# Kernel tuning notes

Hardware: AMD Instinct MI355X
Metric: run time of the kernel (lower is better)

The kernel has to match this reference:

```python
"""Hybrid decoder trunk: DEPTH post-norm (DeepNorm) layers with adaLN conditioning.

Each layer applies two conditioned sub-layers:
  1. a parallel-branch token mixer (Griffin/Hawk-style gated merge) with
     A) causal sliding-window grouped-query attention (window 128) with learned
        per-head attention sinks, ALiBi distance penalty, in banded blocks;
     B) causal dilated sliding-window attention (LongNet mixture of dilations),
        head groups (128,1),(512,4),(2048,16), keys gathered by stride, group
        outputs mixed by their softmax denominators;
     both branches read one combined input projection, are lifted to D_MODEL,
     merged by per-channel sigmoid gates and passed through one output projection;
  2. a dense SwiGLU FFN.
  x <- LayerNorm(alpha * x + gate_c * sublayer(x * (1 + scale_c) + shift_c)).

Inputs: x (BATCH, SEQ, D_MODEL), c (BATCH, D_MODEL), per-layer parameters stacked
over a leading DEPTH axis. Output: (BATCH, SEQ, D_MODEL).
"""
import jax, jax.numpy as jnp
from jax import lax
import numpy as np

D_MODEL = 1024
BATCH = 2
SEQ = 16384
DEPTH = 4

HEAD_DIM = 64
A_Q_HEADS = 8
A_KV_HEADS = 2
A_WINDOW = 128
B_GROUPS = ((128, 1), (512, 4), (2048, 16))
B_HEADS_PER_GROUP = 4
B_HEADS = B_HEADS_PER_GROUP * len(B_GROUPS)
N_ATTN_HEADS = A_Q_HEADS + B_HEADS
BLOCK = 128
A_Q_W = A_Q_HEADS * HEAD_DIM
A_KV_W = A_KV_HEADS * HEAD_DIM
B_W = B_HEADS * HEAD_DIM
B_OUT_W = B_HEADS_PER_GROUP * HEAD_DIM
IN_SPLITS = (A_Q_W, A_KV_W, A_KV_W, B_W, B_W, B_W, D_MODEL, D_MODEL)
IN_W = sum(IN_SPLITS)
D_FF = ((8 * D_MODEL + 3 * 256 - 1) // (3 * 256)) * 256
DN_ALPHA = (2 * DEPTH) ** 0.25
DN_BETA = (8 * DEPTH) ** -0.25
LN_EPS = 1e-5
NEG_INF = -1e30


def layer_norm(x, g, b):
    xf = x.astype(jnp.float32)
    mu = xf.mean(-1, keepdims=True)
    var = jnp.square(xf - mu).mean(-1, keepdims=True)
    y = (xf - mu) * lax.rsqrt(var + LN_EPS)
    return (y * g.astype(jnp.float32) + b.astype(jnp.float32)).astype(x.dtype)


def alibi_slopes(n):
    return jnp.exp2(-8.0 * jnp.arange(1, n + 1, dtype=jnp.float32) / n)


def banded_attention(q, k, v, slopes, max_dist, stride, sinks=None):
    """Causal banded attention: query t sees keys s with 0 <= t-s <= max_dist.
    q: (b, L, H, dh); k, v: (b, L, Hkv, dh); slopes: (H,); ALiBi penalty uses the
    real token distance (t-s)*stride. Optional per-head sink logits (H,) join the
    softmax denominator. Returns o (b, L, H, dh) and log-denominator lse (b, L, H)."""
    bt, L, H, dh = q.shape
    hkv = k.shape[2]
    G = H // hkv
    nb = -(-L // BLOCK)
    Lp = nb * BLOCK
    q = jnp.pad(q, ((0, 0), (0, Lp - L), (0, 0), (0, 0)))
    kv_pad = ((0, 0), (BLOCK, Lp - L), (0, 0), (0, 0))
    k = jnp.pad(k, kv_pad).reshape(bt, nb + 1, BLOCK, hkv, dh)
    v = jnp.pad(v, kv_pad).reshape(bt, nb + 1, BLOCK, hkv, dh)
    kw = jnp.concatenate([k[:, :-1], k[:, 1:]], axis=2)
    vw = jnp.concatenate([v[:, :-1], v[:, 1:]], axis=2)
    qb = q.reshape(bt, nb, BLOCK, hkv, G, dh)
    s = jnp.einsum('bnqhgd,bnshd->bnhgqs', qb, kw,
                   preferred_element_type=jnp.float32) * (dh ** -0.5)
    qi = jnp.arange(BLOCK)[:, None]
    sj = jnp.arange(2 * BLOCK)[None, :]
    dist = qi + BLOCK - sj
    kpos = jnp.arange(nb)[:, None] * BLOCK + jnp.arange(2 * BLOCK)[None, :] - BLOCK
    valid = ((dist >= 0) & (dist <= max_dist))[None] & (kpos >= 0)[:, None, :]
    bias = -(slopes.astype(jnp.float32).reshape(hkv, G, 1, 1)
             * (dist * stride).astype(jnp.float32))
    s = jnp.where(valid[None, :, None, None], s + bias, NEG_INF)
    m = s.max(-1)
    if sinks is not None:
        sink = sinks.astype(jnp.float32).reshape(1, 1, hkv, G, 1)
        m = jnp.maximum(m, sink)
    e = jnp.exp(s - m[..., None])
    den = e.sum(-1)
    if sinks is not None:
        den = den + jnp.exp(sink - m)
    lse = m + jnp.log(den)
    p = (e / den[..., None]).astype(v.dtype)
    o = jnp.einsum('bnhgqs,bnshd->bnqhgd', p, vw).reshape(bt, Lp, H, dh)[:, :L]
    lse = lse.transpose(0, 1, 4, 2, 3).reshape(bt, Lp, H)[:, :L]
    return o, lse


def dilated_group(q, k, v, slopes, window, dilation):
    """Query t attends to t, t-d, t-2d, ... down to t-window (keys gathered by
    stride d): fold the sequence into d residue classes, then band of window/d."""
    b, S, h, dh = q.shape
    n = S // dilation

    def fold(t):
        return t.reshape(b, n, dilation, h, dh).transpose(0, 2, 1, 3, 4).reshape(b * dilation, n, h, dh)

    o, lse = banded_attention(fold(q), fold(k), fold(v), slopes, window // dilation, dilation)
    o = o.reshape(b, dilation, n, h, dh).transpose(0, 2, 1, 3, 4).reshape(b, S, h, dh)
    lse = lse.reshape(b, dilation, n, h).transpose(0, 2, 1, 3).reshape(b, S, h)
    return o, lse


def token_mixer(u, w_in, sinks, w_a, w_b, w_o):
    b, S, _ = u.shape
    idx = list(np.cumsum(IN_SPLITS)[:-1])
    qa, ka, va, qb, kb, vb, ga, gb = jnp.split(u @ w_in, idx, axis=-1)
    slopes = alibi_slopes(N_ATTN_HEADS)
    ya, _ = banded_attention(qa.reshape(b, S, A_Q_HEADS, HEAD_DIM),
                             ka.reshape(b, S, A_KV_HEADS, HEAD_DIM),
                             va.reshape(b, S, A_KV_HEADS, HEAD_DIM),
                             slopes[:A_Q_HEADS], A_WINDOW - 1, 1, sinks)
    ya = ya.reshape(b, S, A_Q_W)
    gshape = (b, S, len(B_GROUPS), B_HEADS_PER_GROUP, HEAD_DIM)
    qb, kb, vb = qb.reshape(gshape), kb.reshape(gshape), vb.reshape(gshape)
    outs, lses = [], []
    for g, (window, dilation) in enumerate(B_GROUPS):
        lo = A_Q_HEADS + g * B_HEADS_PER_GROUP
        o, l = dilated_group(qb[:, :, g], kb[:, :, g], vb[:, :, g],
                             slopes[lo:lo + B_HEADS_PER_GROUP], window, dilation)
        outs.append(o)
        lses.append(l)
    wts = jax.nn.softmax(jnp.stack(lses), axis=0)
    yb = (jnp.stack(outs) * wts[..., None].astype(u.dtype)).sum(0).reshape(b, S, B_OUT_W)
    merged = jax.nn.sigmoid(ga) * (ya @ w_a) + jax.nn.sigmoid(gb) * (yb @ w_b)
    return merged @ w_o


def swiglu(u, w_gate, w_up, w_down):
    return (jax.nn.silu(u @ w_gate) * (u @ w_up)) @ w_down


def setup_inputs(seed: int = 0) -> dict:
    key = jax.random.key(seed)
    ks = jax.random.split(key, 20)
    nrm = lambda k, shape, s: jax.random.normal(k, shape, jnp.float32) * s
    L, D = DEPTH, D_MODEL
    return {
        "x": nrm(ks[0], (BATCH, SEQ, D), 1.0),
        "c": nrm(ks[1], (BATCH, D), 1.0),
        "w_ada": nrm(ks[2], (L, D, 6 * D), 0.5 * D ** -0.5),
        "b_ada": nrm(ks[3], (L, 6 * D), 0.02),
        "w_in": nrm(ks[4], (L, D, IN_W), D ** -0.5),
        "sinks": nrm(ks[5], (L, A_Q_HEADS), 0.5),
        "w_a": nrm(ks[6], (L, A_Q_W, D), A_Q_W ** -0.5),
        "w_b": nrm(ks[7], (L, B_OUT_W, D), B_OUT_W ** -0.5),
        "w_o": nrm(ks[8], (L, D, D), DN_BETA * D ** -0.5),
        "ln1_g": 1.0 + nrm(ks[9], (L, D), 0.02),
        "ln1_b": nrm(ks[10], (L, D), 0.02),
        "w_gate": nrm(ks[11], (L, D, D_FF), D ** -0.5),
        "w_up": nrm(ks[12], (L, D, D_FF), D ** -0.5),
        "w_down": nrm(ks[13], (L, D_FF, D), DN_BETA * D_FF ** -0.5),
        "ln2_g": 1.0 + nrm(ks[14], (L, D), 0.02),
        "ln2_b": nrm(ks[15], (L, D), 0.02),
    }


def reference(x, c, w_ada, b_ada, w_in, sinks, w_a, w_b, w_o, ln1_g, ln1_b,
              w_gate, w_up, w_down, ln2_g, ln2_b):
    sc = jax.nn.silu(c)
    for l in range(DEPTH):
        mod = (sc @ w_ada[l] + b_ada[l])[:, None, :]
        sh1, s1, g1, sh2, s2, g2 = jnp.split(mod, 6, axis=-1)
        u = x * (1 + s1) + sh1
        x = layer_norm(DN_ALPHA * x + g1 * token_mixer(u, w_in[l], sinks[l], w_a[l], w_b[l], w_o[l]),
                       ln1_g[l], ln1_b[l])
        u = x * (1 + s2) + sh2
        x = layer_norm(DN_ALPHA * x + g2 * swiglu(u, w_gate[l], w_up[l], w_down[l]),
                       ln2_g[l], ln2_b[l])
    return x
```

## Files before the change

### kernel.hip

```cpp
#include <hip/hip_runtime.h>
#include <hip/hip_cooperative_groups.h>
#include <cstdio>
#include <cstdint>
namespace cg = cooperative_groups;

constexpr int BATCH = 2, SEQ = 16384, DM = 1024, DEPTH = 4, NTOK = BATCH * SEQ;
constexpr int INW = 5120, DFF = 2816, NGU = 2 * DFF;
constexpr int QA_OFF = 0, KA_OFF = 512, VA_OFF = 640, QB_OFF = 768, KB_OFF = 1536, VB_OFF = 2304, GA_OFF = 3072, GB_OFF = 4096;
constexpr float LN_EPS = 1e-5f;
constexpr float DN_ALPHA = 1.681792830507429f;
constexpr float LOG2E = 1.4426950408889634f;
constexpr float QSCALE = 0.125f * LOG2E;

namespace pg8 {
#define PG8_LAS __attribute__((address_space(3)))
typedef unsigned short bf16_t;
typedef short bf16x8 __attribute__((ext_vector_type(8)));
typedef float f32x4 __attribute__((ext_vector_type(4)));
typedef unsigned u32x4 __attribute__((ext_vector_type(4)));
constexpr int BM = 256, BK = 64, HALF = 128, HTB = HALF * BK * 2  , STAGE_BYTES = 8 * HTB, NXCD = 8, WGM = 8;

__host__ __device__ __forceinline__ int lds_byte(int r, int c) { const int st = (r >> 4) * 2 + (c >> 5), rr = r & 15, cc = c & 31, ob = rr * 64 + cc * 2; return st * 1024 + (ob ^ (((ob >> 9) & 1) << 5)); }
__host__ __device__ __forceinline__ void stage_rc(int b, int& R, int& C) { const int st = b / 1024, sb = b % 1024, swz = sb ^ (((sb >> 9) & 1) << 5); R = (st >> 1) * 16 + swz / 64; C = (st & 1) * 32 + (swz % 64) / 2; }
__host__ __device__ __forceinline__ int perm32(int rho) { const int n = rho >> 4, i = rho & 15; return 8 * (i >> 2) + 4 * n + (i & 3); }

struct Unit { int pm, pn; };
struct Gemm { const bf16_t* A; const bf16_t* Bt; int M, N, K; };

struct StaticOrder {
    int nM, nN, nwg, G, c;
    __host__ __device__ void init(int M, int N, int G_, int c_) { nM = M / BM; nN = N / BM; nwg = nM * nN; G = G_; c = c_; }
    __host__ __device__ bool next(int i, Unit& u) const {
        const long L = (long)i * G + c; if (L >= nwg) return false;
        int wgid = (int)L; { const int q = nwg / NXCD, r = nwg % NXCD, xcd = wgid % NXCD, off = wgid / NXCD; wgid = (xcd < r ? xcd * (q + 1) : r * (q + 1) + (xcd - r) * q) + off; }
        const int nig = WGM * nN, gid = wgid / nig, fm = gid * WGM, gsz = (nM - fm) < WGM ? (nM - fm) : WGM;
        u.pm = fm + ((wgid % nig) % gsz); u.pn = (wgid % nig) / gsz; return true;
    }
    __device__ __forceinline__ void a_ready(const Unit&) const {}
    __device__ __forceinline__ void done(const Unit&) const {}
};

__device__ __forceinline__ unsigned cvt_pk_bf16(float lo, float hi) { unsigned r; asm volatile("v_cvt_pk_bf16_f32 %0, %1, %2" : "=v"(r) : "v"(lo), "v"(hi)); return r; }
__device__ __forceinline__ float bf_lo(unsigned w) { return __uint_as_float(w << 16); }
__device__ __forceinline__ float bf_hi(unsigned w) { return __uint_as_float(w & 0xffff0000u); }
__device__ __forceinline__ float fast_sigmoid(float v) { return __builtin_amdgcn_rcpf(1.0f + __builtin_amdgcn_exp2f(-v * 1.4426950408889634f)); }

struct EpiIn {
    static constexpr bool PERM = true, AFTER_DRAIN = false;
    bf16_t* O; float qscale;
    __device__ __forceinline__ void operator()(const f32x4 (&acc)[2][2][4][2], const Unit& u, int wr, int wc, int fr, int fq) const {
        const int row0 = u.pm * BM + wr * 64 + fr, col0 = u.pn * BM + wc * 32 + 8 * fq;
        const int mode = (u.pn <= 1 || (u.pn >= 3 && u.pn <= 5)) ? 1 : (u.pn >= 12 ? 2 : 0);
#pragma unroll
        for (int ai = 0; ai < 2; ++ai)
#pragma unroll
            for (int m = 0; m < 4; ++m) { bf16_t* rowp = O + (size_t)(row0 + ai * HALF + m * 16) * 5120 + col0;
#pragma unroll
                for (int bj = 0; bj < 2; ++bj) { f32x4 v0 = acc[ai][bj][m][0], v1 = acc[ai][bj][m][1];
                    if (mode == 1) { v0 = v0 * qscale; v1 = v1 * qscale; }
                    else if (mode == 2) {
#pragma unroll
                        for (int e = 0; e < 4; ++e) { v0[e] = fast_sigmoid(v0[e]); v1[e] = fast_sigmoid(v1[e]); } }
                    u32x4 w; w.x = cvt_pk_bf16(v0[0], v0[1]); w.y = cvt_pk_bf16(v0[2], v0[3]); w.z = cvt_pk_bf16(v1[0], v1[1]); w.w = cvt_pk_bf16(v1[2], v1[3]);
                    *(u32x4*)(rowp + bj * HALF) = w; } }
    }
};
template <bool ACCUM> struct EpiGate {
    static constexpr bool PERM = true, AFTER_DRAIN = false;
    bf16_t* O; const bf16_t* G; int goff;
    __device__ __forceinline__ void operator()(const f32x4 (&acc)[2][2][4][2], const Unit& u, int wr, int wc, int fr, int fq) const {
        const int row0 = u.pm * BM + wr * 64 + fr, col0 = u.pn * BM + wc * 32 + 8 * fq;
#pragma unroll
        for (int ai = 0; ai < 2; ++ai)
#pragma unroll
            for (int m = 0; m < 4; ++m) { const size_t row = (size_t)(row0 + ai * HALF + m * 16); bf16_t* rowp = O + row * 1024 + col0; const bf16_t* gp = G + row * 5120 + goff + col0;
#pragma unroll
                for (int bj = 0; bj < 2; ++bj) { const f32x4 v0 = acc[ai][bj][m][0], v1 = acc[ai][bj][m][1];
                    const u32x4 g = *(const u32x4*)(gp + bj * HALF);
                    float o[8];
                    o[0] = bf_lo(g.x) * v0[0]; o[1] = bf_hi(g.x) * v0[1]; o[2] = bf_lo(g.y) * v0[2]; o[3] = bf_hi(g.y) * v0[3];
                    o[4] = bf_lo(g.z) * v1[0]; o[5] = bf_hi(g.z) * v1[1]; o[6] = bf_lo(g.w) * v1[2]; o[7] = bf_hi(g.w) * v1[3];
                    if (ACCUM) { const u32x4 p = *(const u32x4*)(rowp + bj * HALF);
                        o[0] += bf_lo(p.x); o[1] += bf_hi(p.x); o[2] += bf_lo(p.y); o[3] += bf_hi(p.y); o[4] += bf_lo(p.z); o[5] += bf_hi(p.z); o[6] += bf_lo(p.w); o[7] += bf_hi(p.w); }
                    u32x4 w; w.x = cvt_pk_bf16(o[0], o[1]); w.y = cvt_pk_bf16(o[2], o[3]); w.z = cvt_pk_bf16(o[4], o[5]); w.w = cvt_pk_bf16(o[6], o[7]);
                    *(u32x4*)(rowp + bj * HALF) = w; }
                asm volatile("" ::: "memory"); }
    }
};
struct EpiRes {
    static constexpr bool PERM = false, AFTER_DRAIN = false;
    const float* xres; float* z; const float* gmod0; const float* gmod1; float alpha;
    __device__ __forceinline__ void operator()(const f32x4 (&acc)[2][2][4][2], const Unit& u, int wr, int wc, int fr, int fq) const {
        const int row0 = u.pm * BM + wr * 64 + fr, col0 = u.pn * BM + wc * 32 + 4 * fq;
        const float* gm = (u.pm < 64) ? gmod0 : gmod1;
        f32x4 gv[2][2];
#pragma unroll
        for (int bj = 0; bj < 2; ++bj)
#pragma unroll
            for (int n = 0; n < 2; ++n) gv[bj][n] = *(const f32x4*)(gm + col0 + bj * HALF + n * 16);
#pragma unroll
        for (int ai = 0; ai < 2; ++ai)
#pragma unroll
            for (int m = 0; m < 4; ++m) { const size_t off = (size_t)(row0 + ai * HALF + m * 16) * 1024 + col0;
#pragma unroll
                for (int bj = 0; bj < 2; ++bj)
#pragma unroll
                    for (int n = 0; n < 2; ++n) { const f32x4 xv = *(const f32x4*)(xres + off + bj * HALF + n * 16);
                        *(f32x4*)(z + off + bj * HALF + n * 16) = xv * alpha + gv[bj][n] * acc[ai][bj][m][n]; } }
    }
};
struct EpiSwiGLU {
    static constexpr bool PERM = true, AFTER_DRAIN = false;
    bf16_t* O;
    __device__ __forceinline__ void operator()(const f32x4 (&acc)[2][2][4][2], const Unit& u, int wr, int wc, int fr, int fq) const {
        const int row0 = u.pm * BM + wr * 64 + fr, col0 = u.pn * HALF + wc * 32 + 8 * fq;
#pragma unroll
        for (int ai = 0; ai < 2; ++ai)
#pragma unroll
            for (int m = 0; m < 4; ++m) { bf16_t* rowp = O + (size_t)(row0 + ai * HALF + m * 16) * 2816 + col0;
                float o[8];
#pragma unroll
                for (int n = 0; n < 2; ++n)
#pragma unroll
                    for (int e = 0; e < 4; ++e) { const float g = acc[ai][0][m][n][e], up = acc[ai][1][m][n][e]; o[4 * n + e] = g * fast_sigmoid(g) * up; }
                u32x4 w; w.x = cvt_pk_bf16(o[0], o[1]); w.y = cvt_pk_bf16(o[2], o[3]); w.z = cvt_pk_bf16(o[4], o[5]); w.w = cvt_pk_bf16(o[6], o[7]);
                *(u32x4*)(rowp) = w; }
    }
};

template <class Epi, class Sched, bool ALIGN_EPI = false, bool SP2 = false>
__device__ __forceinline__ void gemm_phase(PG8_LAS unsigned char* lds, const Gemm g, const Sched& S, const Epi& E) {
    int tid_ = threadIdx.x; asm volatile("" : "+v"(tid_)); const int tid = tid_, wid = __builtin_amdgcn_readfirstlane(tid >> 6), lane = tid & 63, wr = wid >> 2, wc = wid & 3, fr = lane & 15, fq = lane >> 4;
    const int K = g.K, nt = K / BK;
    unsigned voffA[2], voffB[2];
#pragma unroll
    for (int i = 0; i < 2; ++i) { int R, C; stage_rc(tid * 16 + i * 8192, R, C); const int Rb = Epi::PERM ? ((R & ~31) + perm32(R & 31)) : R;
        voffA[i] = (unsigned)(R * K + C) * 2u; voffB[i] = (unsigned)(Rb * K + C) * 2u; }
    const size_t kstep = (size_t)(BK * 2);
    const size_t hstep = (size_t)HALF * K * 2;
    const size_t tstep = 2 * hstep;
    const unsigned ldsw = (unsigned)wid * 1024u;
    const int aoff = lds_byte(wr * 64 + fr, fq * 8), boff = lds_byte(wc * 32 + fr, fq * 8);
#define PG8_SA(b, h) (((b) * 2 + (h)) * HTB)
#define PG8_SB(b, h) ((4 + (b) * 2 + (h)) * HTB)
#define PG8_STAGE(bufoff, gbase, voff) do { _Pragma("unroll") for (int _i = 0; _i < 2; ++_i) \
        __builtin_amdgcn_global_load_lds((const unsigned*)((const char*)(gbase) + (voff)[_i]), (PG8_LAS unsigned*)(lds + (bufoff) + ldsw + _i * 8192), 16, 0, 0); } while (0)
#define PG8_LDA(dst, b, h) do { _Pragma("unroll") for (int m = 0; m < 4; ++m) _Pragma("unroll") for (int k = 0; k < 2; ++k) dst[m][k] = *(const PG8_LAS bf16x8*)(lds + PG8_SA(b, h) + aoff + m * 2048 + k * 1024); } while (0)
#define PG8_LDB(dst, b, h) do { _Pragma("unroll") for (int n = 0; n < 2; ++n) _Pragma("unroll") for (int k = 0; k < 2; ++k) dst[n][k] = *(const PG8_LAS bf16x8*)(lds + PG8_SB(b, h) + boff + n * 2048 + k * 1024); } while (0)
#define PG8_MMA(ai, bj, At, Bt) do { __builtin_amdgcn_s_setprio(1); _Pragma("unroll") for (int m = 0; m < 4; ++m) _Pragma("unroll") for (int n = 0; n < 2; ++n) _Pragma("unroll") for (int k = 0; k < 2; ++k) \
        acc[ai][bj][m][n] = __builtin_amdgcn_mfma_f32_16x16x32_bf16(Bt[n][k], At[m][k], acc[ai][bj][m][n], 0, 0, 0); __builtin_amdgcn_s_setprio(0); } while (0)
#define PG8_WAIT_V(n) asm volatile("s_waitcnt vmcnt(" #n ")" ::: "memory")
#define PG8_WAIT_L(n) asm volatile("s_waitcnt lgkmcnt(" #n ")" ::: "memory")
#define PG8_BAR __builtin_amdgcn_s_barrier()
#define PG8_SCHED __builtin_amdgcn_sched_barrier(0)
    Unit cur, nxt; int ui = 0;
    if (!S.next(0, cur)) return;
    f32x4 acc[2][2][4][2];
#pragma unroll
    for (int a = 0; a < 2; ++a)
#pragma unroll
        for (int b = 0; b < 2; ++b)
#pragma unroll
            for (int m = 0; m < 4; ++m)
#pragma unroll
                for (int n = 0; n < 2; ++n) acc[a][b][m][n] = (f32x4){0.f, 0.f, 0.f, 0.f};
    bf16x8 At[4][2], B0[2][2], B1[2][2];
    const char* cA = (const char*)g.A + (size_t)cur.pm * tstep; const char* cB = (const char*)g.Bt + (size_t)cur.pn * tstep;
    S.a_ready(cur);
    if constexpr (SP2) {
        PG8_STAGE(PG8_SB(0, 0), cB, voffB); PG8_STAGE(PG8_SB(0, 1), cB + hstep, voffB); PG8_STAGE(PG8_SA(0, 0), cA, voffA); PG8_STAGE(PG8_SA(0, 1), cA + hstep, voffA);
        if (wr == 1) PG8_BAR;
        PG8_WAIT_V(2); PG8_BAR;
        PG8_STAGE(PG8_SB(1, 0), cB + kstep, voffB); PG8_STAGE(PG8_SA(1, 0), cA + kstep, voffA); PG8_STAGE(PG8_SB(1, 1), cB + hstep + kstep, voffB);
        PG8_WAIT_V(6); PG8_BAR;
    } else {
        PG8_STAGE(PG8_SB(0, 0), cB, voffB); PG8_STAGE(PG8_SA(0, 0), cA, voffA); PG8_STAGE(PG8_SB(0, 1), cB + hstep, voffB); PG8_STAGE(PG8_SA(0, 1), cA + hstep, voffA);
        if (wr == 1) PG8_BAR;
        PG8_WAIT_V(4); PG8_BAR;
        PG8_STAGE(PG8_SB(1, 0), cB + kstep, voffB); PG8_STAGE(PG8_SA(1, 0), cA + kstep, voffA); PG8_STAGE(PG8_SB(1, 1), cB + hstep + kstep, voffB);
        PG8_WAIT_V(6); PG8_BAR;
    }
    for (;;) {
        const bool has_next = S.next(ui + 1, nxt);
        const char* nA = has_next ? (const char*)g.A + (size_t)nxt.pm * tstep : cA; const char* nB = has_next ? (const char*)g.Bt + (size_t)nxt.pn * tstep : cB;
        for (int t = 0; t < nt; t += 2) {
            const bool last = (t == nt - 2);
            const char* a1 = cA + (size_t)(t + 1) * kstep;
            const char* a2 = last ? nA : cA + (size_t)(t + 2) * kstep; const char* b2 = last ? nB : cB + (size_t)(t + 2) * kstep;
            const char* a3 = a2 + kstep; const char* b3 = b2 + kstep;
            if (last && has_next) S.a_ready(nxt);
            if constexpr (SP2) {
            PG8_LDB(B0, 0, 0); PG8_LDB(B1, 0, 1); PG8_SCHED; PG8_LDA(At, 0, 0); PG8_STAGE(PG8_SA(1, 1), a1 + hstep, voffA);
            PG8_WAIT_V(8); PG8_WAIT_L(0); PG8_BAR; PG8_MMA(0, 0, At, B0); PG8_MMA(0, 1, At, B1); PG8_BAR; PG8_SCHED;
            PG8_LDA(At, 0, 1); PG8_STAGE(PG8_SB(0, 0), b2, voffB); PG8_STAGE(PG8_SB(0, 1), b2 + hstep, voffB); PG8_STAGE(PG8_SA(0, 0), a2, voffA);
            PG8_WAIT_V(8); PG8_WAIT_L(0); PG8_BAR; PG8_MMA(1, 0, At, B0); PG8_MMA(1, 1, At, B1); PG8_BAR; PG8_SCHED;
            PG8_LDB(B0, 1, 0); PG8_LDB(B1, 1, 1); PG8_SCHED; PG8_LDA(At, 1, 0); PG8_STAGE(PG8_SA(0, 1), a2 + hstep, voffA);
            PG8_WAIT_V(8); PG8_WAIT_L(0); PG8_BAR; PG8_MMA(0, 0, At, B0); PG8_MMA(0, 1, At, B1); PG8_BAR; PG8_SCHED;
            PG8_LDA(At, 1, 1); PG8_STAGE(PG8_SB(1, 0), b3, voffB); PG8_STAGE(PG8_SB(1, 1), b3 + hstep, voffB); PG8_STAGE(PG8_SA(1, 0), a3, voffA);
            PG8_WAIT_V(8); PG8_WAIT_L(0); PG8_BAR; PG8_MMA(1, 0, At, B0); PG8_MMA(1, 1, At, B1); PG8_BAR; PG8_SCHED;
            } else {
            PG8_LDB(B0, 0, 0); PG8_SCHED; PG8_LDA(At, 0, 0); PG8_STAGE(PG8_SA(1, 1), a1 + hstep, voffA);
            PG8_WAIT_L(8); PG8_BAR; PG8_WAIT_L(0); PG8_MMA(0, 0, At, B0); PG8_BAR; PG8_SCHED;
            PG8_LDB(B1, 0, 1); PG8_STAGE(PG8_SB(0, 0), b2, voffB);
            PG8_BAR; PG8_WAIT_L(0); PG8_MMA(0, 1, At, B1); PG8_BAR;
            PG8_LDA(At, 0, 1); PG8_STAGE(PG8_SA(0, 0), a2, voffA);
            PG8_BAR; PG8_WAIT_L(0); PG8_MMA(1, 0, At, B0); PG8_BAR; PG8_SCHED;
            PG8_STAGE(PG8_SB(0, 1), b2 + hstep, voffB);
            PG8_WAIT_V(6); PG8_BAR; PG8_MMA(1, 1, At, B1); PG8_BAR;
            PG8_LDB(B0, 1, 0); PG8_SCHED; PG8_LDA(At, 1, 0); PG8_STAGE(PG8_SA(0, 1), a2 + hstep, voffA);
            PG8_WAIT_L(8); PG8_BAR; PG8_WAIT_L(0); PG8_MMA(0, 0, At, B0); PG8_BAR; PG8_SCHED;
            PG8_LDB(B1, 1, 1); PG8_STAGE(PG8_SB(1, 0), b3, voffB);
            PG8_BAR; PG8_WAIT_L(0); PG8_MMA(0, 1, At, B1); PG8_BAR;
            PG8_LDA(At, 1, 1); PG8_STAGE(PG8_SA(1, 0), a3, voffA);
            PG8_BAR; PG8_WAIT_L(0); PG8_MMA(1, 0, At, B0); PG8_BAR; PG8_SCHED;
            PG8_STAGE(PG8_SB(1, 1), b3 + hstep, voffB);
            PG8_WAIT_V(6); PG8_BAR; PG8_MMA(1, 1, At, B1); PG8_BAR;
            }
        }
        if constexpr (ALIGN_EPI) { if (wr == 0) PG8_BAR; }
        if constexpr (!Epi::AFTER_DRAIN) { E(acc, cur, wr, wc, fr, fq); S.done(cur); }
        if (!has_next) break;
#pragma unroll
        for (int a = 0; a < 2; ++a)
#pragma unroll
            for (int b = 0; b < 2; ++b)
#pragma unroll
                for (int m = 0; m < 4; ++m)
#pragma unroll
                    for (int n = 0; n < 2; ++n) acc[a][b][m][n] = (f32x4){0.f, 0.f, 0.f, 0.f};
        cur = nxt; cA = nA; cB = nB; ++ui;
        if constexpr (ALIGN_EPI) { if (wr == 1) PG8_BAR; }
    }
    PG8_WAIT_V(0);
    if constexpr (!ALIGN_EPI) { if (wr == 0) PG8_BAR; }
    PG8_BAR;
    if constexpr (Epi::AFTER_DRAIN) { E.fused(acc, cur, wr, wc, fr, fq, lds, wid, lane); S.done(cur); }
#undef PG8_SA
#undef PG8_SB
#undef PG8_STAGE
#undef PG8_LDA
#undef PG8_LDB
#undef PG8_MMA
#undef PG8_WAIT_V
#undef PG8_WAIT_L
#undef PG8_BAR
#undef PG8_SCHED
}
}

#define LAS __attribute__((address_space(3)))
typedef unsigned short bf16;
typedef unsigned v4u __attribute__((ext_vector_type(4)));
typedef unsigned v2u __attribute__((ext_vector_type(2)));
typedef float f32x4 __attribute__((ext_vector_type(4)));
typedef float f32x16 __attribute__((ext_vector_type(16)));
typedef short bf16x8 __attribute__((ext_vector_type(8)));
typedef short v4i16_t __attribute__((ext_vector_type(4)));
using pg8::cvt_pk_bf16; using pg8::bf_lo; using pg8::bf_hi;

constexpr int NWAVES = 8, NTHREADS = 512;
constexpr int LDS_BYTES = 147456;
constexpr size_t MiB = 1u << 20;
constexpr size_t WS_MOD = 0;
constexpr size_t WS_LSE = 1 * MiB;
constexpr size_t WS_W = 3 * MiB;
constexpr size_t W_IN = 0, W_A = 10 * MiB, W_B = 11 * MiB, W_O = 12 * MiB, W_GU = 14 * MiB, W_D = 25 * MiB;
constexpr size_t WS_U = 34 * MiB;
constexpr size_t WS_YA = 98 * MiB;
constexpr size_t WS_YB = 130 * MiB;
constexpr size_t WS_QKVG = 146 * MiB;
constexpr size_t WS_END = 466 * MiB;

struct Params {
    const float *x, *c, *w_ada, *b_ada, *w_in, *sinks, *w_a, *w_b, *w_o, *ln1_g, *ln1_b, *w_gate, *w_up, *w_down, *ln2_g, *ln2_b;
    float* out; unsigned char* ws;
};

__device__ __forceinline__ int opaque_tid() { int t = threadIdx.x; asm volatile("" : "+v"(t)); return t; }
__device__ __forceinline__ float wave_sum(float v) {
#pragma unroll
    for (int o = 1; o < 64; o <<= 1) v += __shfl_xor(v, o);
    return v;
}

__device__ __forceinline__ void phase_mods(const Params& P, unsigned char* lds) {
    float* red = (float*)lds;
    float* mod = (float*)(P.ws + WS_MOD);
    const int tid = opaque_tid(), kg = tid >> 4, cl = tid & 15;
    for (int item = blockIdx.x; item < DEPTH * 96; item += gridDim.x) {
        const int l = item / 96, j0 = (item % 96) * 64;
        const float* w = P.w_ada + (size_t)l * DM * 6 * DM + j0 + 4 * cl;
        f32x4 a0 = {0.f, 0.f, 0.f, 0.f}, a1 = {0.f, 0.f, 0.f, 0.f};
#pragma unroll 8
        for (int kk = 0; kk < 32; ++kk) { const int k = kg * 32 + kk;
            const f32x4 wv = *(const f32x4*)(w + (size_t)k * 6 * DM);
            const float c0 = P.c[k], c1 = P.c[DM + k];
            const float s0 = c0 / (1.f + __expf(-c0)), s1 = c1 / (1.f + __expf(-c1));
            a0 += wv * s0; a1 += wv * s1; }
        float* rp = red + (kg * 16 + cl) * 8;
        rp[0] = a0[0]; rp[1] = a0[1]; rp[2] = a0[2]; rp[3] = a0[3]; rp[4] = a1[0]; rp[5] = a1[1]; rp[6] = a1[2]; rp[7] = a1[3];
        __syncthreads();
        if (tid < 128) { const int c2 = tid >> 3, i = tid & 7; float s = 0.f;
#pragma unroll 8
            for (int g = 0; g < 32; ++g) s += red[(g * 16 + c2) * 8 + i];
            const int b = i >> 2, col = j0 + 4 * c2 + (i & 3);
            mod[(size_t)(l * 2 + b) * 6 * DM + col] = s + P.b_ada[(size_t)l * 6 * DM + col]; }
        __syncthreads();
    }
}

__device__ __forceinline__ unsigned f2bf(float f) { unsigned u = __builtin_bit_cast(unsigned, f); return (u + 0x7fffu + ((u >> 16) & 1u)) >> 16; }
__device__ __forceinline__ unsigned pk2(float lo, float hi) { return f2bf(lo) | (f2bf(hi) << 16); }
__device__ __forceinline__ void transpose_item(const float* W, int K, int N, bf16* WT, int mode, float* scr, int item, int lane) {
    const int nblk = N / 32, kb = item / nblk, nb = item % nblk, k0 = 64 * kb, n0 = 32 * nb;
    const int drow0 = (mode == 0) ? n0 : ((n0 >> 7) * 256 + (n0 & 127) + (mode == 2 ? 128 : 0));
#pragma unroll 8
    for (int i = 0; i < 32; ++i) { const int kk = 2 * i + (lane >> 5); scr[kk * 33 + (lane & 31)] = W[(size_t)(k0 + kk) * N + n0 + (lane & 31)]; }
    asm volatile("s_waitcnt lgkmcnt(0)" ::: "memory");
    const int c = lane & 7;
#pragma unroll
    for (int j = 0; j < 4; ++j) { const int n = (lane >> 3) + 8 * j; const float* s = scr + (8 * c) * 33 + n;
        v4u o; o.x = pk2(s[0 * 33], s[1 * 33]); o.y = pk2(s[2 * 33], s[3 * 33]); o.z = pk2(s[4 * 33], s[5 * 33]); o.w = pk2(s[6 * 33], s[7 * 33]);
        *(v4u*)(WT + (size_t)(drow0 + n) * K + k0 + 8 * c) = o; }
    asm volatile("s_waitcnt lgkmcnt(0)" ::: "memory");
}
__device__ __forceinline__ void phase_weights(const Params& P, int l, unsigned char* lds) {
    const int tid = opaque_tid(), lane = tid & 63, wave = tid >> 6;
    float* scr = (float*)(lds + wave * 16384);
    bf16* Wb = (bf16*)(P.ws + WS_W);
    constexpr int I_IN = 16 * 160, I_A = 8 * 32, I_B = 4 * 32, I_O = 16 * 32, I_G = 16 * 88, I_D = 44 * 32;
    constexpr int NITEMS = I_IN + I_A + I_B + I_O + 2 * I_G + I_D;
    const int gw = blockIdx.x * NWAVES + wave, NGW = gridDim.x * NWAVES;
    for (int it = gw; it < NITEMS; it += NGW) {
        int r = it;
        if (r < I_IN) { transpose_item(P.w_in + (size_t)l * DM * INW, DM, INW, Wb + W_IN / 2, 0, scr, r, lane); continue; } r -= I_IN;
        if (r < I_A) { transpose_item(P.w_a + (size_t)l * 512 * DM, 512, DM, Wb + W_A / 2, 0, scr, r, lane); continue; } r -= I_A;
        if (r < I_B) { transpose_item(P.w_b + (size_t)l * 256 * DM, 256, DM, Wb + W_B / 2, 0, scr, r, lane); continue; } r -= I_B;
        if (r < I_O) { transpose_item(P.w_o + (size_t)l * DM * DM, DM, DM, Wb + W_O / 2, 0, scr, r, lane); continue; } r -= I_O;
        if (r < I_G) { transpose_item(P.w_gate + (size_t)l * DM * DFF, DM, DFF, Wb + W_GU / 2, 1, scr, r, lane); continue; } r -= I_G;
        if (r < I_G) { transpose_item(P.w_up + (size_t)l * DM * DFF, DM, DFF, Wb + W_GU / 2, 2, scr, r, lane); continue; } r -= I_G;
        transpose_item(P.w_down + (size_t)l * DFF * DM, DFF, DM, Wb + W_D / 2, 0, scr, r, lane);
    }
}

template <bool DO_LN, bool WRITE_X, bool WRITE_U>
__device__ __forceinline__ void phase_rows(const float* src, float* xdst, bf16* udst, const float* gamma, const float* beta, const float* modl, int sc_off, int sh_off) {
    const int tid = opaque_tid(), lane = tid & 63, wave = tid >> 6;
    const int gw = blockIdx.x * NWAVES + wave, NGW = gridDim.x * NWAVES;
    for (int m = gw; m < NTOK; m += NGW) {
        const f32x4* xr = (const f32x4*)(src + (size_t)m * DM) + lane;
        f32x4 v[4];
#pragma unroll
        for (int j = 0; j < 4; ++j) v[j] = xr[64 * j];
        if (DO_LN) {
            float s = 0.f;
#pragma unroll
            for (int j = 0; j < 4; ++j) s += (v[j].x + v[j].y) + (v[j].z + v[j].w);
            const float mean = wave_sum(s) * (1.f / DM); float s2 = 0.f;
#pragma unroll
            for (int j = 0; j < 4; ++j) { v[j] = v[j] - mean; s2 += (v[j].x * v[j].x + v[j].y * v[j].y) + (v[j].z * v[j].z + v[j].w * v[j].w); }
            const float rstd = 1.f / sqrtf(wave_sum(s2) * (1.f / DM) + LN_EPS);
#pragma unroll
            for (int j = 0; j < 4; ++j) { const f32x4 g = ((const f32x4*)gamma)[lane + 64 * j], b = ((const f32x4*)beta)[lane + 64 * j]; v[j] = v[j] * rstd * g + b; }
        }
        if (WRITE_X) { f32x4* xo = (f32x4*)(xdst + (size_t)m * DM) + lane;
#pragma unroll
            for (int j = 0; j < 4; ++j) xo[64 * j] = v[j]; }
        if (WRITE_U) { const float* mb = modl + (m >= SEQ ? 6 * DM : 0); v2u* uo = (v2u*)(udst + (size_t)m * DM) + lane;
#pragma unroll
            for (int j = 0; j < 4; ++j) { const f32x4 sc = ((const f32x4*)(mb + sc_off))[lane + 64 * j], sh = ((const f32x4*)(mb + sh_off))[lane + 64 * j];
                const f32x4 uu = v[j] * (sc + 1.0f) + sh; v2u w; w.x = cvt_pk_bf16(uu.x, uu.y); w.y = cvt_pk_bf16(uu.z, uu.w); uo[64 * j] = w; } }
    }
}

constexpr int KV_STRIDE = 144;
constexpr int KV_ROWS = 384;
constexpr int LDS_K = 0, LDS_V = KV_ROWS * KV_STRIDE;
__device__ __forceinline__ v4i16_t tr_read(const LAS unsigned char* p) { return __builtin_amdgcn_ds_read_tr16_b64_v4i16((LAS v4i16_t*)p); }

__device__ __forceinline__ void phase_attention(const Params& P, int layer, LAS unsigned char* lds) {
    const int tid = opaque_tid(), lane = tid & 63, wave = __builtin_amdgcn_readfirstlane(tid >> 6), r32 = lane & 31, hi = lane >> 5;
    const bf16* QKVG = (const bf16*)(P.ws + WS_QKVG);
    bf16* OG = (bf16*)(P.ws + WS_U);
    bf16* YA = (bf16*)(P.ws + WS_YA);
    float* LSE = (float*)(P.ws + WS_LSE);
    for (int u = blockIdx.x; u < 2560; u += gridDim.x) {
        int b, d, r, n0, nrows, kcol, vcol, qcol, q0, sidx, maxdist, opitch, ocol; bf16* obase; float m_init, l_init; int lse_idx = -1;
        if (u < 1536) {
            const int blk = u & 63, t = u >> 6; b = t / 12; const int g = (t % 12) >> 2, j = t & 3;
            d = 1 << (2 * g); const int nblk = 64 >> (2 * g); r = blk / nblk; n0 = (blk % nblk) * 256; nrows = 384;
            kcol = KB_OFF + g * 256 + j * 64; vcol = VB_OFF + g * 256 + j * 64; qcol = QB_OFF + g * 256 + j * 64; q0 = n0 + 32 * wave;
            sidx = 8 + 4 * g + j; maxdist = 128; obase = OG; opitch = 768; ocol = g * 256 + j * 64; m_init = -1e30f; l_init = 0.f; lse_idx = g * 4 + j;
        } else {
            const int ua = u - 1536, blk = ua & 255, t = ua >> 8; b = t >> 1; const int kvh = t & 1; d = 1; r = 0; n0 = blk * 64; nrows = 192;
            kcol = KA_OFF + kvh * 64; vcol = VA_OFF + kvh * 64; const int head = kvh * 4 + (wave >> 1); qcol = QA_OFF + head * 64; q0 = n0 + 32 * (wave & 1);
            sidx = head; maxdist = 127; obase = YA; opitch = 512; ocol = head * 64; m_init = P.sinks[layer * 8 + head] * LOG2E; l_init = (hi == 0) ? 1.f : 0.f;
        }
        const float slope2 = exp2f(-8.0f * (float)(sidx + 1) / 20.0f) * (float)d * LOG2E;
        bf16x8 qf[4];
        { const size_t qtok = (size_t)b * SEQ + r + (size_t)d * (q0 + r32); const bf16* qp = QKVG + qtok * INW + qcol + 8 * hi;
#pragma unroll
          for (int d0 = 0; d0 < 4; ++d0) qf[d0] = *(const bf16x8*)(qp + 16 * d0); }
        { v4u kr[6], vr[6];
#pragma unroll
          for (int it = 0; it < 6; ++it) { const int c = tid + it * NTHREADS; const int R = c >> 3, ch = c & 7; const int kn = n0 - 128 + R;
              kr[it] = (v4u){0u, 0u, 0u, 0u}; vr[it] = (v4u){0u, 0u, 0u, 0u};
              if (R < nrows && kn >= 0) { const bf16* src = QKVG + ((size_t)b * SEQ + r + (size_t)d * kn) * INW + 8 * ch; kr[it] = *(const v4u*)(src + kcol); vr[it] = *(const v4u*)(src + vcol); } }
#pragma unroll
          for (int it = 0; it < 6; ++it) { const int c = tid + it * NTHREADS; const int R = c >> 3, ch = c & 7;
              if (R < nrows) { *(LAS v4u*)(lds + LDS_K + R * KV_STRIDE + 16 * ch) = kr[it]; *(LAS v4u*)(lds + LDS_V + R * KV_STRIDE + 16 * ch) = vr[it]; } } }
        __syncthreads();
        float m = m_init, l = l_init; f32x16 o0, o1;
#pragma unroll
        for (int i = 0; i < 16; ++i) { o0[i] = 0.f; o1[i] = 0.f; }
        const int rowb = q0 - n0;
        const int kappa = (r32 & ~12) | ((r32 & 4) << 1) | ((r32 & 8) >> 1);
        const LAS unsigned char* kbase = lds + LDS_K + (rowb + kappa) * KV_STRIDE + 16 * hi;
        const LAS unsigned char* vbase = lds + LDS_V + (rowb + 8 * hi + ((lane & 15) >> 2)) * KV_STRIDE + (16 * ((lane >> 4) & 1) + 4 * (lane & 3)) * 2;
#pragma unroll 1
        for (int jt = 0; jt < 5; ++jt) {
            f32x16 S;
#pragma unroll
            for (int i = 0; i < 16; ++i) S[i] = 0.f;
#pragma unroll
            for (int d0 = 0; d0 < 4; ++d0) { const bf16x8 kf = *(const LAS bf16x8*)(kbase + jt * 32 * KV_STRIDE + 32 * d0); S = __builtin_amdgcn_mfma_f32_32x32x16_bf16(kf, qf[d0], S, 0, 0, 0); }
            const int dist0 = r32 + 128 - 32 * jt - 8 * hi, kn0 = q0 - 128 + 32 * jt + 8 * hi;
            float mx = -INFINITY;
#pragma unroll
            for (int i = 0; i < 16; ++i) { const int off = (i & 7) + 16 * (i >> 3); const int dist = dist0 - off, key = kn0 + off;
                const bool valid = (dist >= 0) && (dist <= maxdist) && (key >= 0);
                S[i] = valid ? (S[i] - slope2 * (float)dist) : -INFINITY; mx = fmaxf(mx, S[i]); }
            mx = fmaxf(mx, __shfl_xor(mx, 32));
            const float mn = fmaxf(m, mx), alpha = __builtin_amdgcn_exp2f(m - mn); m = mn;
            float ls = 0.f;
#pragma unroll
            for (int i = 0; i < 16; ++i) { S[i] = __builtin_amdgcn_exp2f(S[i] - mn); ls += S[i]; }
            l = l * alpha + ls;
#pragma unroll
            for (int i = 0; i < 16; ++i) { o0[i] *= alpha; o1[i] *= alpha; }
            bf16x8 pf[2];
#pragma unroll
            for (int s = 0; s < 2; ++s) { v4u w; w.x = cvt_pk_bf16(S[8 * s + 0], S[8 * s + 1]); w.y = cvt_pk_bf16(S[8 * s + 2], S[8 * s + 3]); w.z = cvt_pk_bf16(S[8 * s + 4], S[8 * s + 5]); w.w = cvt_pk_bf16(S[8 * s + 6], S[8 * s + 7]);
                pf[s] = __builtin_bit_cast(bf16x8, w); }
#pragma unroll
            for (int s = 0; s < 2; ++s) {
                const LAS unsigned char* vp = vbase + (jt * 32 + 16 * s) * KV_STRIDE;
                const v4i16_t a0 = tr_read(vp), a1 = tr_read(vp + 4 * KV_STRIDE), b0 = tr_read(vp + 64), b1 = tr_read(vp + 4 * KV_STRIDE + 64);
                const bf16x8 vf0 = (bf16x8){a0[0], a0[1], a0[2], a0[3], a1[0], a1[1], a1[2], a1[3]};
                const bf16x8 vf1 = (bf16x8){b0[0], b0[1], b0[2], b0[3], b1[0], b1[1], b1[2], b1[3]};
                o0 = __builtin_amdgcn_mfma_f32_32x32x16_bf16(vf0, pf[s], o0, 0, 0, 0);
                o1 = __builtin_amdgcn_mfma_f32_32x32x16_bf16(vf1, pf[s], o1, 0, 0, 0);
            }
        }
        l += __shfl_xor(l, 32);
        const float inv = 1.0f / l;
        { const size_t otok = (size_t)b * SEQ + r + (size_t)d * (q0 + r32); bf16* op = obase + otok * opitch + ocol + 4 * hi;
#pragma unroll
          for (int g4 = 0; g4 < 4; ++g4) {
              v2u w0, w1; w0.x = cvt_pk_bf16(o0[4 * g4] * inv, o0[4 * g4 + 1] * inv); w0.y = cvt_pk_bf16(o0[4 * g4 + 2] * inv, o0[4 * g4 + 3] * inv);
              w1.x = cvt_pk_bf16(o1[4 * g4] * inv, o1[4 * g4 + 1] * inv); w1.y = cvt_pk_bf16(o1[4 * g4 + 2] * inv, o1[4 * g4 + 3] * inv);
              *(v2u*)(op + 8 * g4) = w0; *(v2u*)(op + 32 + 8 * g4) = w1; }
          if (lse_idx >= 0 && hi == 0) LSE[otok * 12 + lse_idx] = m + __builtin_amdgcn_logf(l); }
        __syncthreads();
    }
}

__device__ __forceinline__ void phase_combine(const Params& P) {
    const bf16* OG = (const bf16*)(P.ws + WS_U); bf16* YB = (bf16*)(P.ws + WS_YB); const float* LSE = (const float*)(P.ws + WS_LSE);
    const int nth = gridDim.x * NTHREADS;
    for (int idx = blockIdx.x * NTHREADS + opaque_tid(); idx < NTOK * 32; idx += nth) {
        const int tok = idx >> 5, ch = idx & 31, j = ch >> 3;
        const float l0 = LSE[(size_t)tok * 12 + j], l1 = LSE[(size_t)tok * 12 + 4 + j], l2 = LSE[(size_t)tok * 12 + 8 + j];
        const float M = fmaxf(l0, fmaxf(l1, l2));
        float w0 = __builtin_amdgcn_exp2f(l0 - M), w1 = __builtin_amdgcn_exp2f(l1 - M), w2 = __builtin_amdgcn_exp2f(l2 - M);
        const float inv = 1.0f / (w0 + w1 + w2); w0 *= inv; w1 *= inv; w2 *= inv;
        const bf16* op = OG + (size_t)tok * 768 + ch * 8;
        const v4u a = *(const v4u*)op, b = *(const v4u*)(op + 256), c = *(const v4u*)(op + 512);
        v4u o;
        o.x = cvt_pk_bf16(w0 * bf_lo(a.x) + w1 * bf_lo(b.x) + w2 * bf_lo(c.x), w0 * bf_hi(a.x) + w1 * bf_hi(b.x) + w2 * bf_hi(c.x));
        o.y = cvt_pk_bf16(w0 * bf_lo(a.y) + w1 * bf_lo(b.y) + w2 * bf_lo(c.y), w0 * bf_hi(a.y) + w1 * bf_hi(b.y) + w2 * bf_hi(c.y));
        o.z = cvt_pk_bf16(w0 * bf_lo(a.z) + w1 * bf_lo(b.z) + w2 * bf_lo(c.z), w0 * bf_hi(a.z) + w1 * bf_hi(b.z) + w2 * bf_hi(c.z));
        o.w = cvt_pk_bf16(w0 * bf_lo(a.w) + w1 * bf_lo(b.w) + w2 * bf_lo(c.w), w0 * bf_hi(a.w) + w1 * bf_hi(b.w) + w2 * bf_hi(c.w));
        *(v4u*)(YB + (size_t)tok * 256 + ch * 8) = o;
    }
}

template <int l> __device__ __forceinline__ void layer_body(const Params& P, cg::grid_group& grid, unsigned char* lds, LAS unsigned char* L, int G, int bid, float* mod, bf16* Wb, bf16* U, bf16* YA, bf16* YB, bf16* QKVG) {
        const float* modl = mod + (size_t)l * 2 * 6 * DM;
        { pg8::Gemm g{U, Wb + W_IN / 2, NTOK, INW, DM}; pg8::StaticOrder S; S.init(NTOK, INW, G, bid);
          pg8::EpiIn E{QKVG, QSCALE};
          pg8::gemm_phase<pg8::EpiIn, pg8::StaticOrder, true, true>(L, g, S, E); }
        grid.sync();
        phase_attention(P, l, L);
        grid.sync();
        phase_combine(P);
        grid.sync();
        { pg8::Gemm g{YA, Wb + W_A / 2, NTOK, DM, 512}; pg8::StaticOrder S; S.init(NTOK, DM, G, bid);
          pg8::EpiGate<false> E{U, QKVG, GA_OFF};
          pg8::gemm_phase<pg8::EpiGate<false>, pg8::StaticOrder, true, true>(L, g, S, E); }
        { pg8::Gemm g{YB, Wb + W_B / 2, NTOK, DM, 256}; pg8::StaticOrder S; S.init(NTOK, DM, G, bid);
          pg8::EpiGate<true> E{U, QKVG, GB_OFF};
          pg8::gemm_phase<pg8::EpiGate<true>, pg8::StaticOrder, true, true>(L, g, S, E); }
        grid.sync();
        { pg8::Gemm g{U, Wb + W_O / 2, NTOK, DM, DM}; pg8::StaticOrder S; S.init(NTOK, DM, G, bid);
          pg8::EpiRes E{l == 0 ? P.x : P.out, P.out, modl + 2 * DM, modl + 6 * DM + 2 * DM, DN_ALPHA};
          pg8::gemm_phase<pg8::EpiRes, pg8::StaticOrder, true, true>(L, g, S, E); }
        grid.sync();
        phase_rows<true, true, true>(P.out, P.out, U, P.ln1_g + l * DM, P.ln1_b + l * DM, modl, 4 * DM, 3 * DM);
        grid.sync();
        { pg8::Gemm g{U, Wb + W_GU / 2, NTOK, NGU, DM}; pg8::StaticOrder S; S.init(NTOK, NGU, G, bid);
          pg8::EpiSwiGLU E{QKVG};
          pg8::gemm_phase<pg8::EpiSwiGLU, pg8::StaticOrder, true, true>(L, g, S, E); }
        grid.sync();
        { pg8::Gemm g{QKVG, Wb + W_D / 2, NTOK, DM, DFF}; pg8::StaticOrder S; S.init(NTOK, DM, G, bid);
          pg8::EpiRes E{P.out, P.out, modl + 5 * DM, modl + 6 * DM + 5 * DM, DN_ALPHA};
          pg8::gemm_phase<pg8::EpiRes, pg8::StaticOrder, true, true>(L, g, S, E); }
        grid.sync();
        if (l + 1 < DEPTH) {
            phase_rows<true, true, true>(P.out, P.out, U, P.ln2_g + l * DM, P.ln2_b + l * DM, modl + 2 * 6 * DM, 1 * DM, 0 * DM);
            phase_weights(P, l + 1, lds);
            grid.sync();
        } else {
            phase_rows<true, true, false>(P.out, P.out, nullptr, P.ln2_g + l * DM, P.ln2_b + l * DM, nullptr, 0, 0);
        }
}

__global__ void __launch_bounds__(NTHREADS, 2) fwd_megakernel(Params P) {
    extern __shared__ __attribute__((aligned(16))) unsigned char lds[];
    cg::grid_group grid = cg::this_grid();
    LAS unsigned char* L = (LAS unsigned char*)lds;
    const int G = gridDim.x, bid = blockIdx.x;
    unsigned char* ws = P.ws;
    float* mod = (float*)(ws + WS_MOD);
    bf16* Wb = (bf16*)(ws + WS_W);
    bf16* U = (bf16*)(ws + WS_U); bf16* YA = (bf16*)(ws + WS_YA); bf16* YB = (bf16*)(ws + WS_YB); bf16* QKVG = (bf16*)(ws + WS_QKVG);

    phase_mods(P, lds);
    phase_weights(P, 0, lds);
    grid.sync();
    phase_rows<false, false, true>(P.x, nullptr, U, nullptr, nullptr, mod, 1 * DM, 0 * DM);
    grid.sync();

    layer_body<0>(P, grid, lds, L, G, bid, mod, Wb, U, YA, YB, QKVG);
    layer_body<1>(P, grid, lds, L, G, bid, mod, Wb, U, YA, YB, QKVG);
    layer_body<2>(P, grid, lds, L, G, bid, mod, Wb, U, YA, YB, QKVG);
    layer_body<3>(P, grid, lds, L, G, bid, mod, Wb, U, YA, YB, QKVG);
}

extern "C" void kernel_launch(void* const* d_in, const int* in_sizes, int n_in, void* d_out, int out_size, void* d_ws, size_t ws_size, hipStream_t stream) {
    static int grid = 0;
    if (grid == 0) {
        if (n_in != 16 || in_sizes[0] != NTOK * DM || out_size != NTOK * DM || ws_size < WS_END) { fprintf(stderr, "kernel_launch: unexpected shapes (n_in %d, in0 %d, out %d, ws %zu)\n", n_in, n_in > 0 ? in_sizes[0] : -1, out_size, ws_size); grid = -1; return; }
        int dev = 0, cus = 0, per_cu = 0;
        hipGetDevice(&dev); hipDeviceGetAttribute(&cus, hipDeviceAttributeMultiprocessorCount, dev);
        hipFuncSetAttribute((const void*)fwd_megakernel, hipFuncAttributeMaxDynamicSharedMemorySize, LDS_BYTES);
        hipOccupancyMaxActiveBlocksPerMultiprocessor(&per_cu, (const void*)fwd_megakernel, NTHREADS, LDS_BYTES);
        (void)hipGetLastError();
        if (per_cu < 1) { fprintf(stderr, "kernel_launch: occupancy query says %d blocks per CU\n", per_cu); per_cu = 1; }
        grid = cus;
    }
    if (grid < 0) return;
    Params p{};
    p.x = (const float*)d_in[0]; p.c = (const float*)d_in[1]; p.w_ada = (const float*)d_in[2]; p.b_ada = (const float*)d_in[3]; p.w_in = (const float*)d_in[4]; p.sinks = (const float*)d_in[5];
    p.w_a = (const float*)d_in[6]; p.w_b = (const float*)d_in[7]; p.w_o = (const float*)d_in[8]; p.ln1_g = (const float*)d_in[9]; p.ln1_b = (const float*)d_in[10];
    p.w_gate = (const float*)d_in[11]; p.w_up = (const float*)d_in[12]; p.w_down = (const float*)d_in[13]; p.ln2_g = (const float*)d_in[14]; p.ln2_b = (const float*)d_in[15];
    p.out = (float*)d_out; p.ws = (unsigned char*)d_ws;
    void* args[] = {&p};
    hipError_t e = hipLaunchCooperativeKernel((const void*)fwd_megakernel, dim3(grid), dim3(NTHREADS), args, LDS_BYTES, stream);
    if (e != hipSuccess) fprintf(stderr, "kernel_launch: cooperative launch failed: %s (grid %d)\n", hipGetErrorString(e), grid);
}
```

Measured before the change: 6.106 ms.

## Replace cooperative grid.sync with hierarchical per-XCD atomic barrier

Swaps the cooperative-groups grid barrier between megakernel phases for a custom two-level barrier. Blocks first arrive on a per-XCD counter, and one representative per XCD then joins a top-level generation counter, with spin timeouts as a safety valve. This is meant to cut cross-die atomic traffic and barrier latency across the roughly 40 grid-wide syncs. In exchange it adds hand-rolled memory fences and spin loops that risk ordering bugs, and it falls back silently when a spin times out.

```diff
diff --git a/kernel.hip b/kernel.hip
--- a/kernel.hip
+++ b/kernel.hip
@@ -258,10 +258,81 @@
 typedef short v4i16_t __attribute__((ext_vector_type(4)));
 using pg8::cvt_pk_bf16; using pg8::bf_lo; using pg8::bf_hi;
 
+#define XB_TMO      128
+#define XB_XCNT(j)  (256  + 64 * (j))
+#define XB_XSUB(j)  (1280 + 64 * (j))
+#define XB_XGEN(j)  (2304 + 64 * (j))
+#define XB_TOP      3328
+#define XB_TOPGEN   3392
+#define XCD_BAR_WORDS 3456
+#define XB_SPIN_CAP (1u << 18)
+
+__device__ __forceinline__ unsigned xb_ld(unsigned* p)              { return __hip_atomic_load(p, __ATOMIC_RELAXED, __HIP_MEMORY_SCOPE_AGENT); }
+__device__ __forceinline__ unsigned xb_add(unsigned* p, unsigned v) { return __hip_atomic_fetch_add(p, v, __ATOMIC_RELAXED, __HIP_MEMORY_SCOPE_AGENT); }
+__device__ __forceinline__ unsigned xb_xcc_id() { return (unsigned)__builtin_amdgcn_s_getreg((3 << 11) | 20) & 0xFu; }
+#define XB_SPIN(cond, bar) do { unsigned _sp = 0; while (cond) { __builtin_amdgcn_s_sleep(1); \
+    if ((++_sp & 255u) == 0u) { if (xb_ld(&(bar)[XB_TMO])) break; if (_sp > XB_SPIN_CAP) { atomicAdd(&(bar)[XB_TMO], 1u); break; } } } } while (0)
+
+struct XcdBarrier {
+    unsigned* bar; unsigned x;
+    volatile LAS unsigned* st;
+};
+
+__device__ __forceinline__ XcdBarrier xcd_barrier_post(unsigned* bar, volatile LAS unsigned* st) {
+    XcdBarrier b; b.bar = bar; b.x = xb_xcc_id(); b.st = st;
+    if (threadIdx.x == 0) (void)xb_add(&bar[XB_XCNT(b.x)], 1u);
+    return b;
+}
+__device__ __forceinline__ void xcd_barrier_complete(unsigned* bar, unsigned x, unsigned& nloc, unsigned& nx) {
+    const unsigned G = gridDim.x * gridDim.y * gridDim.z;
+    unsigned sum, cnt, mine, sp = 0u;
+    for (;;) {
+        sum = 0u; cnt = 0u; mine = 0u;
+#pragma unroll
+        for (unsigned j = 0; j < 16; ++j) { const unsigned c = xb_ld(&bar[XB_XCNT(j)]); sum += c; cnt += (c > 0u) ? 1u : 0u; mine = (j == x) ? c : mine; }
+        if (sum == G) break;
+        __builtin_amdgcn_s_sleep(1);
+        if ((++sp & 255u) == 0u) { if (xb_ld(&bar[XB_TMO])) break; if (sp > XB_SPIN_CAP) { atomicAdd(&bar[XB_TMO], 1u); break; } }
+    }
+    nloc = mine > 0u ? mine : 1u; nx = cnt > 0u ? cnt : 1u;
+}
+
+__device__ __forceinline__ void xcd_barrier(const XcdBarrier& b) {
+    asm volatile("s_waitcnt vmcnt(0)" ::: "memory");
+    __syncthreads();
+    if (threadIdx.x == 0) {
+        unsigned* bar = b.bar;
+        __builtin_amdgcn_s_waitcnt(0);
+        unsigned nloc = b.st[0], nx = b.st[1];
+        if (nloc == 0u) { xcd_barrier_complete(bar, b.x, nloc, nx); b.st[0] = nloc; b.st[1] = nx; }
+        const unsigned old = xb_add(&bar[XB_XSUB(b.x)], 1u);
+        const unsigned gen = old / nloc;
+        if (old + 1u == (gen + 1u) * nloc) {
+            __builtin_amdgcn_fence(__ATOMIC_RELEASE, "agent");
+            asm volatile("s_waitcnt vmcnt(0)" ::: "memory");
+            const unsigned og = xb_add(&bar[XB_TOP], 1u);
+            const unsigned tg = og / nx;
+            if (og + 1u == (tg + 1u) * nx) xb_add(&bar[XB_TOPGEN], 1u);
+            else XB_SPIN(xb_ld(&bar[XB_TOPGEN]) == tg, bar);
+            __builtin_amdgcn_fence(__ATOMIC_ACQUIRE, "agent");
+            xb_add(&bar[XB_XGEN(b.x)], 1u);
+            asm volatile("s_waitcnt vmcnt(0)" ::: "memory");
+        } else {
+            XB_SPIN(xb_ld(&bar[XB_XGEN(b.x)]) == gen, bar);
+            __builtin_amdgcn_fence(__ATOMIC_ACQUIRE, "agent");
+            asm volatile("s_waitcnt vmcnt(0)" ::: "memory");
+        }
+    }
+    __syncthreads();
+}
+
+
 constexpr int NWAVES = 8, NTHREADS = 512;
 constexpr int LDS_BYTES = 147456;
+constexpr int MISC_OFF = 131072 + 320;
 constexpr size_t MiB = 1u << 20;
 constexpr size_t WS_MOD = 0;
+constexpr size_t WS_BAR = 512 * 1024;
 constexpr size_t WS_LSE = 1 * MiB;
 constexpr size_t WS_W = 3 * MiB;
 constexpr size_t W_IN = 0, W_A = 10 * MiB, W_B = 11 * MiB, W_O = 12 * MiB, W_GU = 14 * MiB, W_D = 25 * MiB;
@@ -485,41 +556,41 @@
     }
 }
 
-template <int l> __device__ __forceinline__ void layer_body(const Params& P, cg::grid_group& grid, unsigned char* lds, LAS unsigned char* L, int G, int bid, float* mod, bf16* Wb, bf16* U, bf16* YA, bf16* YB, bf16* QKVG) {
+template <int l> __device__ __forceinline__ void layer_body(const Params& P, const XcdBarrier& bar, unsigned char* lds, LAS unsigned char* L, int G, int bid, float* mod, bf16* Wb, bf16* U, bf16* YA, bf16* YB, bf16* QKVG) {
         const float* modl = mod + (size_t)l * 2 * 6 * DM;
         { pg8::Gemm g{U, Wb + W_IN / 2, NTOK, INW, DM}; pg8::StaticOrder S; S.init(NTOK, INW, G, bid);
           pg8::EpiIn E{QKVG, QSCALE};
           pg8::gemm_phase<pg8::EpiIn, pg8::StaticOrder, true, true>(L, g, S, E); }
-        grid.sync();
+        xcd_barrier(bar);
         phase_attention(P, l, L);
-        grid.sync();
+        xcd_barrier(bar);
         phase_combine(P);
-        grid.sync();
+        xcd_barrier(bar);
         { pg8::Gemm g{YA, Wb + W_A / 2, NTOK, DM, 512}; pg8::StaticOrder S; S.init(NTOK, DM, G, bid);
           pg8::EpiGate<false> E{U, QKVG, GA_OFF};
           pg8::gemm_phase<pg8::EpiGate<false>, pg8::StaticOrder, true, true>(L, g, S, E); }
         { pg8::Gemm g{YB, Wb + W_B / 2, NTOK, DM, 256}; pg8::StaticOrder S; S.init(NTOK, DM, G, bid);
           pg8::EpiGate<true> E{U, QKVG, GB_OFF};
           pg8::gemm_phase<pg8::EpiGate<true>, pg8::StaticOrder, true, true>(L, g, S, E); }
-        grid.sync();
+        xcd_barrier(bar);
         { pg8::Gemm g{U, Wb + W_O / 2, NTOK, DM, DM}; pg8::StaticOrder S; S.init(NTOK, DM, G, bid);
           pg8::EpiRes E{l == 0 ? P.x : P.out, P.out, modl + 2 * DM, modl + 6 * DM + 2 * DM, DN_ALPHA};
           pg8::gemm_phase<pg8::EpiRes, pg8::StaticOrder, true, true>(L, g, S, E); }
-        grid.sync();
+        xcd_barrier(bar);
         phase_rows<true, true, true>(P.out, P.out, U, P.ln1_g + l * DM, P.ln1_b + l * DM, modl, 4 * DM, 3 * DM);
-        grid.sync();
+        xcd_barrier(bar);
         { pg8::Gemm g{U, Wb + W_GU / 2, NTOK, NGU, DM}; pg8::StaticOrder S; S.init(NTOK, NGU, G, bid);
           pg8::EpiSwiGLU E{QKVG};
           pg8::gemm_phase<pg8::EpiSwiGLU, pg8::StaticOrder, true, true>(L, g, S, E); }
-        grid.sync();
+        xcd_barrier(bar);
         { pg8::Gemm g{QKVG, Wb + W_D / 2, NTOK, DM, DFF}; pg8::StaticOrder S; S.init(NTOK, DM, G, bid);
           pg8::EpiRes E{P.out, P.out, modl + 5 * DM, modl + 6 * DM + 5 * DM, DN_ALPHA};
           pg8::gemm_phase<pg8::EpiRes, pg8::StaticOrder, true, true>(L, g, S, E); }
-        grid.sync();
+        xcd_barrier(bar);
         if (l + 1 < DEPTH) {
             phase_rows<true, true, true>(P.out, P.out, U, P.ln2_g + l * DM, P.ln2_b + l * DM, modl + 2 * 6 * DM, 1 * DM, 0 * DM);
             phase_weights(P, l + 1, lds);
-            grid.sync();
+            xcd_barrier(bar);
         } else {
             phase_rows<true, true, false>(P.out, P.out, nullptr, P.ln2_g + l * DM, P.ln2_b + l * DM, nullptr, 0, 0);
         }
@@ -535,16 +606,22 @@
     bf16* Wb = (bf16*)(ws + WS_W);
     bf16* U = (bf16*)(ws + WS_U); bf16* YA = (bf16*)(ws + WS_YA); bf16* YB = (bf16*)(ws + WS_YB); bf16* QKVG = (bf16*)(ws + WS_QKVG);
 
+    unsigned* barw = (unsigned*)(ws + WS_BAR);
+    if (bid == 0) for (int i = threadIdx.x; i < XCD_BAR_WORDS; i += NTHREADS) __hip_atomic_store(barw + i, 0u, __ATOMIC_RELAXED, __HIP_MEMORY_SCOPE_AGENT);
+    volatile LAS unsigned* MISC = (volatile LAS unsigned*)(L + MISC_OFF);
+    if (threadIdx.x < 32) MISC[threadIdx.x] = 0u;
+    __syncthreads();
     phase_mods(P, lds);
     phase_weights(P, 0, lds);
     grid.sync();
+    const XcdBarrier bar = xcd_barrier_post(barw, MISC + 8);
     phase_rows<false, false, true>(P.x, nullptr, U, nullptr, nullptr, mod, 1 * DM, 0 * DM);
-    grid.sync();
-
-    layer_body<0>(P, grid, lds, L, G, bid, mod, Wb, U, YA, YB, QKVG);
-    layer_body<1>(P, grid, lds, L, G, bid, mod, Wb, U, YA, YB, QKVG);
-    layer_body<2>(P, grid, lds, L, G, bid, mod, Wb, U, YA, YB, QKVG);
-    layer_body<3>(P, grid, lds, L, G, bid, mod, Wb, U, YA, YB, QKVG);
+    xcd_barrier(bar);
+
+    layer_body<0>(P, bar, lds, L, G, bid, mod, Wb, U, YA, YB, QKVG);
+    layer_body<1>(P, bar, lds, L, G, bid, mod, Wb, U, YA, YB, QKVG);
+    layer_body<2>(P, bar, lds, L, G, bid, mod, Wb, U, YA, YB, QKVG);
+    layer_body<3>(P, bar, lds, L, G, bid, mod, Wb, U, YA, YB, QKVG);
 }
 
 extern "C" void kernel_launch(void* const* d_in, const int* in_sizes, int n_in, void* d_out, int out_size, void* d_ws, size_t ws_size, hipStream_t stream) {
```

Result: faster. 5.432 ms (-11.0%).
